# Performance work log

Hardware: AMD Instinct MI355X
Metric: run time of the kernel (lower is better)

The kernel has to match this reference:

```python
import math
import jax, jax.numpy as jnp
from jax import lax

D_MODEL = 1024
BATCH = 32
SEQ = 2048
DEPTH = 4

N_BRANCH = 4
BRANCH_WIDTH = 512
SSD_D_INNER = 512
SSD_HEADDIM = 64
SSD_HEADS = SSD_D_INNER // SSD_HEADDIM
SSD_GROUPS = 2
SSD_STATE = 128
SSD_CONV = 4
SSD_CHUNK = 128
SSD_XBC = SSD_D_INNER + 2 * SSD_GROUPS * SSD_STATE
GMLP_WIDTH = 512
GMLP_GROUPS = 4
GMLP_CHUNK = 128
MLA_HEADS = 4
MLA_Q_RANK = 384
MLA_KV_RANK = 128
MLA_NOPE = 128
MLA_ROPE = 64
MLA_V = 128
MLA_QK = MLA_NOPE + MLA_ROPE
ROPE_THETA = 10000.0
ATTN_BLOCK = 128
SC_WIDTH = 512
SC_KERNEL = 3
D_FF = 2816
NORM_EPS = 1e-6
IN_SIZES = (SSD_D_INNER, SSD_XBC, SSD_HEADS, 2 * GMLP_WIDTH, MLA_Q_RANK, MLA_KV_RANK, MLA_ROPE, 3 * SC_WIDTH, N_BRANCH * D_MODEL)
IN_TOTAL = sum(IN_SIZES)


F32 = jnp.float32


def rms_norm(x, w):
    x32 = x.astype(F32)
    y = x32 * lax.rsqrt(jnp.mean(x32 * x32, axis=-1, keepdims=True) + NORM_EPS)
    return (y * w.astype(F32)).astype(x.dtype)


def split_cols(x, sizes):
    out = []
    off = 0
    for s in sizes:
        out.append(x[..., off:off + s])
        off += s
    return out


def causal_dwconv(x, w):
    K = w.shape[0]
    L = x.shape[1]
    xp = jnp.pad(x, ((0, 0), (K - 1, 0), (0, 0)))
    out = xp[:, 0:L] * w[0]
    for k in range(1, K):
        out = out + xp[:, k:k + L] * w[k]
    return out


def swiglu(h, w_gu, w_down):
    g, u = jnp.split(h @ w_gu, 2, axis=-1)
    return (jax.nn.silu(g) * u) @ w_down


def apply_rope(x, cos, sin):
    x1, x2 = jnp.split(x.astype(F32), 2, axis=-1)
    out = jnp.concatenate([x1 * cos - x2 * sin, x2 * cos + x1 * sin], axis=-1)
    return out.astype(x.dtype)


def ssd_chunked_scan(xh, dt, A, Bg, Cg):
    b, L, H, P = xh.shape
    G, N = Bg.shape[2], Bg.shape[3]
    R = H // G
    Q = SSD_CHUNK
    c = L // Q
    dtc = dt.reshape(b, c, Q, G, R)
    a_cs = jnp.cumsum(dtc * A.reshape(G, R), axis=2)
    xdt = xh.astype(F32).reshape(b, c, Q, G, R, P) * dtc[..., None]
    Bc = Bg.astype(F32).reshape(b, c, Q, G, N)
    Cc = Cg.astype(F32).reshape(b, c, Q, G, N)
    causal = jnp.tril(jnp.ones((Q, Q), bool))[None, None, :, :, None, None]
    seg = a_cs[:, :, :, None] - a_cs[:, :, None, :]
    decay_in = jnp.exp(jnp.where(causal, seg, -jnp.inf))
    cb = jnp.einsum('bctgn,bcsgn->bctsg', Cc, Bc)
    y_diag = jnp.einsum('bctsgr,bcsgrp->bctgrp', cb[..., None] * decay_in, xdt)
    decay_out = jnp.exp(a_cs[:, :, -1:] - a_cs)
    states = jnp.einsum('bcsgn,bcsgrp->bcgrpn', Bc, xdt * decay_out[..., None])
    a_tot = a_cs[:, :, -1]

    def step(h, inp):
        a_c, s_c = inp
        return jnp.exp(a_c)[..., None, None] * h + s_c, h

    h0 = jnp.zeros((b, G, R, P, N), F32)
    _, prev = lax.scan(step, h0, (jnp.moveaxis(a_tot, 1, 0), jnp.moveaxis(states, 1, 0)))
    prev = jnp.moveaxis(prev, 0, 1)
    y_off = jnp.einsum('bctgn,bcgrpn->bctgrp', Cc, prev) * jnp.exp(a_cs)[..., None]
    return (y_diag + y_off).reshape(b, L, H, P).astype(xh.dtype)


def ssd_branch(z, xbc_raw, dt_raw, conv_w, conv_b, dt_bias, a_log, d_skip, norm_w):
    b, L, _ = z.shape
    xbc = jax.nn.silu(causal_dwconv(xbc_raw, conv_w) + conv_b)
    xs, Bm, Cm = split_cols(xbc, (SSD_D_INNER, SSD_GROUPS * SSD_STATE, SSD_GROUPS * SSD_STATE))
    dt = jax.nn.softplus(dt_raw.astype(F32) + dt_bias.astype(F32))
    A = -jnp.exp(a_log.astype(F32))
    xh = xs.reshape(b, L, SSD_HEADS, SSD_HEADDIM)
    y = ssd_chunked_scan(xh, dt, A,
                         Bm.reshape(b, L, SSD_GROUPS, SSD_STATE),
                         Cm.reshape(b, L, SSD_GROUPS, SSD_STATE))
    y = y + d_skip[:, None] * xh
    y = y.reshape(b, L, SSD_D_INNER) * jax.nn.silu(z)
    y = rms_norm(y.reshape(b, L, SSD_GROUPS, SSD_D_INNER // SSD_GROUPS),
                 norm_w.reshape(SSD_GROUPS, SSD_D_INNER // SSD_GROUPS))
    return y.reshape(b, L, SSD_D_INNER)


def gmlp_branch(uv_raw, v_norm, w_s, b_s):
    b, L, _ = uv_raw.shape
    Q = GMLP_CHUNK
    c = L // Q
    dg = GMLP_WIDTH // GMLP_GROUPS
    u, v = jnp.split(jax.nn.gelu(uv_raw, approximate=False), 2, axis=-1)
    v = rms_norm(v, v_norm).reshape(b, c, Q, GMLP_GROUPS, dg)
    w_causal = w_s * jnp.tril(jnp.ones((Q, Q), w_s.dtype))
    sv = jnp.einsum('gts,bcsgd->bctgd', w_causal, v) + b_s.T[:, :, None]
    return u * sv.reshape(b, L, GMLP_WIDTH)


def causal_block_attention(q, k, v, scale):
    b, L, H, dq = q.shape
    nblk = L // ATTN_BLOCK
    qb = jnp.swapaxes(q.reshape(b, nblk, ATTN_BLOCK, H, dq), 0, 1)
    key_pos = jnp.arange(L)

    def one_block(args):
        q_blk, i = args
        s = jnp.einsum('bqhd,bkhd->bhqk', q_blk, k).astype(F32) * scale
        q_pos = i * ATTN_BLOCK + jnp.arange(ATTN_BLOCK)
        mask = key_pos[None, :] <= q_pos[:, None]
        p = jax.nn.softmax(jnp.where(mask, s, -jnp.inf), axis=-1)
        return jnp.einsum('bhqk,bkhd->bqhd', p.astype(v.dtype), v)

    out = lax.map(one_block, (qb, jnp.arange(nblk)))
    return jnp.swapaxes(out, 0, 1).reshape(b, L, H, v.shape[-1])


def mla_branch(q_lat, kv_lat, k_pe, cos, sin, q_norm, w_qb, kv_norm, w_kvb, qk_q, qk_k):
    b, L, _ = q_lat.shape
    H = MLA_HEADS
    q = (rms_norm(q_lat, q_norm) @ w_qb).reshape(b, L, H, MLA_QK)
    kv = (rms_norm(kv_lat, kv_norm) @ w_kvb).reshape(b, L, H, MLA_NOPE + MLA_V)
    k_nope, v = kv[..., :MLA_NOPE], kv[..., MLA_NOPE:]
    k = jnp.concatenate([k_nope, jnp.broadcast_to(k_pe[:, :, None, :], (b, L, H, MLA_ROPE))], axis=-1)
    q = rms_norm(q, qk_q)
    k = rms_norm(k, qk_k)
    q = jnp.concatenate([q[..., :MLA_NOPE], apply_rope(q[..., MLA_NOPE:], cos, sin)], axis=-1)
    k = jnp.concatenate([k[..., :MLA_NOPE], apply_rope(k[..., MLA_NOPE:], cos, sin)], axis=-1)
    o = causal_block_attention(q, k, v, MLA_QK ** -0.5)
    return o.reshape(b, L, H * MLA_V)


def short_conv_branch(sc_raw, conv_w):
    bg, cg, xin = jnp.split(sc_raw, 3, axis=-1)
    return bg * causal_dwconv(cg * xin, conv_w)


def hybrid_mixer(h, cos, sin, w_in, ssd_conv_w, ssd_conv_b, ssd_dt_bias, ssd_a_log, ssd_d, ssd_norm,
                 gmlp_v_norm, gmlp_w_s, gmlp_b_s, mla_q_norm, mla_w_qb, mla_kv_norm, mla_w_kvb,
                 mla_qk_q, mla_qk_k, sc_conv_w, w_branch, w_out):
    b, L, _ = h.shape
    proj = h @ w_in
    z, xbc, dt_raw, uv, q_lat, kv_lat, k_pe, sc, gates = split_cols(proj, IN_SIZES)
    y_a = ssd_branch(z, xbc, dt_raw, ssd_conv_w, ssd_conv_b, ssd_dt_bias, ssd_a_log, ssd_d, ssd_norm)
    y_b = gmlp_branch(uv, gmlp_v_norm, gmlp_w_s, gmlp_b_s)
    y_c = mla_branch(q_lat, kv_lat, k_pe, cos, sin, mla_q_norm, mla_w_qb, mla_kv_norm, mla_w_kvb, mla_qk_q, mla_qk_k)
    y_d = short_conv_branch(sc, sc_conv_w)
    br = jnp.stack([y_a, y_b, y_c, y_d], axis=2)
    per = jnp.einsum('blnd,nde->blne', br, w_branch)
    gate = jax.nn.sigmoid(gates.reshape(b, L, N_BRANCH, D_MODEL))
    return jnp.sum(gate * per, axis=2) @ w_out


def setup_inputs(seed: int = 0) -> dict:
    key = jax.random.key(seed)
    ks = jax.random.split(key, 32)

    def nrm(k, shape, scale):
        return jax.random.normal(k, shape, F32) * scale

    def gain(k, shape):
        return 1.0 + 0.02 * jax.random.normal(k, shape, F32)

    dt0 = jnp.exp(jax.random.uniform(ks[9], (DEPTH, SSD_HEADS), F32, math.log(1e-3), math.log(1e-1)))
    return {
        "x": nrm(ks[0], (BATCH, SEQ, D_MODEL), 1.0),
        "positions": jnp.arange(SEQ, dtype=jnp.int32)[None, :] + jax.random.randint(ks[1], (BATCH, 1), 0, SEQ, dtype=jnp.int32),
        "ffn1_norm": gain(ks[2], (DEPTH, D_MODEL)),
        "ffn1_w_gu": nrm(ks[3], (DEPTH, D_MODEL, 2 * D_FF), D_MODEL ** -0.5),
        "ffn1_w_down": nrm(ks[4], (DEPTH, D_FF, D_MODEL), D_FF ** -0.5),
        "mix_norm": gain(ks[5], (DEPTH, D_MODEL)),
        "w_in": nrm(ks[6], (DEPTH, D_MODEL, IN_TOTAL), D_MODEL ** -0.5),
        "ssd_conv_w": nrm(ks[7], (DEPTH, SSD_CONV, SSD_XBC), SSD_CONV ** -0.5),
        "ssd_conv_b": nrm(ks[8], (DEPTH, SSD_XBC), 0.02),
        "ssd_dt_bias": dt0 + jnp.log(-jnp.expm1(-dt0)),
        "ssd_a_log": jnp.log(jax.random.uniform(ks[10], (DEPTH, SSD_HEADS), F32, 1.0, 16.0)),
        "ssd_d": 1.0 + 0.1 * jax.random.normal(ks[11], (DEPTH, SSD_HEADS), F32),
        "ssd_norm": gain(ks[12], (DEPTH, SSD_D_INNER)),
        "gmlp_v_norm": gain(ks[13], (DEPTH, GMLP_WIDTH)),
        "gmlp_w_s": nrm(ks[14], (DEPTH, GMLP_GROUPS, GMLP_CHUNK, GMLP_CHUNK), GMLP_CHUNK ** -0.5),
        "gmlp_b_s": 1.0 + 0.02 * jax.random.normal(ks[15], (DEPTH, GMLP_GROUPS, GMLP_CHUNK), F32),
        "mla_q_norm": gain(ks[16], (DEPTH, MLA_Q_RANK)),
        "mla_w_qb": nrm(ks[17], (DEPTH, MLA_Q_RANK, MLA_HEADS * MLA_QK), MLA_Q_RANK ** -0.5),
        "mla_kv_norm": gain(ks[18], (DEPTH, MLA_KV_RANK)),
        "mla_w_kvb": nrm(ks[19], (DEPTH, MLA_KV_RANK, MLA_HEADS * (MLA_NOPE + MLA_V)), MLA_KV_RANK ** -0.5),
        "mla_qk_q": gain(ks[20], (DEPTH, MLA_QK)),
        "mla_qk_k": gain(ks[21], (DEPTH, MLA_QK)),
        "sc_conv_w": nrm(ks[22], (DEPTH, SC_KERNEL, SC_WIDTH), SC_KERNEL ** -0.5),
        "w_branch": nrm(ks[23], (DEPTH, N_BRANCH, BRANCH_WIDTH, D_MODEL), BRANCH_WIDTH ** -0.5),
        "w_out": nrm(ks[24], (DEPTH, D_MODEL, D_MODEL), D_MODEL ** -0.5),
        "ffn2_norm": gain(ks[25], (DEPTH, D_MODEL)),
        "ffn2_w_gu": nrm(ks[26], (DEPTH, D_MODEL, 2 * D_FF), D_MODEL ** -0.5),
        "ffn2_w_down": nrm(ks[27], (DEPTH, D_FF, D_MODEL), D_FF ** -0.5),
    }


def reference(x, positions, ffn1_norm, ffn1_w_gu, ffn1_w_down, mix_norm, w_in, ssd_conv_w, ssd_conv_b,
              ssd_dt_bias, ssd_a_log, ssd_d, ssd_norm, gmlp_v_norm, gmlp_w_s, gmlp_b_s, mla_q_norm,
              mla_w_qb, mla_kv_norm, mla_w_kvb, mla_qk_q, mla_qk_k, sc_conv_w, w_branch, w_out,
              ffn2_norm, ffn2_w_gu, ffn2_w_down):
    inv_freq = ROPE_THETA ** (-jnp.arange(0, MLA_ROPE, 2, dtype=F32) / MLA_ROPE)
    ang = positions.astype(F32)[..., None] * inv_freq
    cos = jnp.cos(ang)[:, :, None, :]
    sin = jnp.sin(ang)[:, :, None, :]
# ... rest of the reference not shown
```

## Files before the change

### kernel.hip

```cpp
#include <hip/hip_runtime.h>
#include <hip/hip_cooperative_groups.h>
#include <cstdio>
namespace cg = cooperative_groups;

#ifndef PROBE
#define PROBE 0
#endif
#define REP(bit) _Pragma("unroll 1") for (int rep_ = 0; rep_ < ((PROBE & (bit)) ? 2 : 1); ++rep_)
#ifndef MULTI_LAUNCH
#define MULTI_LAUNCH 0
#endif

__device__ __forceinline__ int tid_now() { int t = threadIdx.x; asm volatile("" : "+v"(t)); return t; }
__device__ __forceinline__ int wg_now() { int t = blockIdx.x; asm volatile("" : "+s"(t)); return t; }
__device__ __forceinline__ int nwg_now() { int t = gridDim.x; asm volatile("" : "+s"(t)); return t; }
namespace pg8 {
#define PG8_LAS __attribute__((address_space(3)))
typedef unsigned short bf16_t;
typedef short bf16x8 __attribute__((ext_vector_type(8)));
typedef float f32x4 __attribute__((ext_vector_type(4)));
typedef unsigned u32x4 __attribute__((ext_vector_type(4)));
constexpr int BM = 256, BK = 64, HALF = 128, HTB = HALF * BK * 2  , STAGE_BYTES = 8 * HTB, NXCD = 8, WGM = 8;

__host__ __device__ __forceinline__ int lds_byte(int r, int c) { const int st = (r >> 4) * 2 + (c >> 5), rr = r & 15, cc = c & 31, ob = rr * 64 + cc * 2; return st * 1024 + (ob ^ (((ob >> 9) & 1) << 5)); }
// ... 189 lines not shown
            asm volatile("s_waitcnt vmcnt(0)" ::: "memory");
        }
    }
    __syncthreads();
}


#define MFMA32(a, b, c) __builtin_amdgcn_mfma_f32_32x32x16_bf16((a), (b), (c), 0, 0, 0)

constexpr int T_ALL = 65536, SEQ = 2048, NGRP = 4, TG = 16384, BPG = 8, PLD = 4864;
constexpr float EPS = 1e-6f;
constexpr size_t SZ_GU = (size_t)5632 * 1024 * 2, SZ_D = (size_t)1024 * 2816 * 2;
constexpr size_t O_WGU1 = 0, O_WD1 = O_WGU1 + SZ_GU, O_WGU2 = O_WD1 + SZ_D, O_WD2 = O_WGU2 + SZ_GU, O_WIN = O_WD2 + SZ_D;
constexpr size_t O_WGATE = O_WIN + (size_t)4864 * 1024 * 2, O_WBR = O_WGATE + (size_t)4096 * 1024 * 2, O_WOUT = O_WBR + (size_t)4 * 1024 * 512 * 2;
constexpr size_t O_WQB = O_WOUT + (size_t)1024 * 1024 * 2, O_WKVB = O_WQB + (size_t)768 * 384 * 2, O_XN = O_WKVB + (size_t)1024 * 256 * 2;
constexpr size_t O_R0 = O_XN + (size_t)T_ALL * 1024 * 2;
constexpr size_t O_H = O_R0;
constexpr size_t O_PROJ = O_R0, O_XBCC = O_PROJ + (size_t)TG * PLD * 2, O_DTB = O_XBCC + (size_t)TG * 1024 * 2, O_AQ = O_DTB + (size_t)TG * 16 * 4;
constexpr size_t O_AKV = O_AQ + (size_t)TG * 384 * 2, O_QRAW = O_AKV + (size_t)TG * 256 * 2, O_KVRAW = O_QRAW + (size_t)TG * 768 * 2;
constexpr size_t O_QF = O_KVRAW + (size_t)TG * 1024 * 2, O_KF = O_QF + (size_t)TG * 768 * 2, O_VT = O_KF + (size_t)TG * 768 * 2;
constexpr size_t O_YRAW = O_VT + (size_t)TG * 512 * 2, O_YA = O_YRAW + (size_t)TG * 512 * 4;
constexpr size_t O_PB = O_YA + (size_t)4 * TG * 512 * 2, O_MIXB = O_PB + (size_t)4 * TG * 1024 * 2;
constexpr size_t O_ST = O_MIXB + (size_t)TG * 1024 * 2, O_ATOT = O_ST + (size_t)BPG * 16 * 8 * 8192 * 4;
constexpr size_t O_BAR = O_ATOT + 4096;
constexpr size_t O_CS = O_BAR + (size_t)XCD_BAR_WORDS * 4 + 256 - ((size_t)XCD_BAR_WORDS * 4) % 256;
constexpr size_t O_SSQ = O_CS + (size_t)T_ALL * 32 * 8;
constexpr size_t O_END = O_SSQ + (size_t)3 * T_ALL * 16 * 4;
constexpr size_t O_END_H = O_H + (size_t)T_ALL * 2816 * 2;
constexpr size_t WS_NEED = O_END > O_END_H ? O_END : O_END_H;
constexpr int LDS_BYTES = 147456;

struct Params { const float* in[28]; float* out; unsigned char* ws; int only_phase; int pad; };

DI unsigned pk2(float a, float b) { f32x2 v = {a, b}; return __builtin_bit_cast(unsigned, __builtin_convertvector(v, bf16v2)); }
DI bf16_t f2bf(float a) { return (bf16_t)(pk2(a, 0.f) & 0xffffu); }
DI float bf2f(bf16_t b) { return __uint_as_float(((unsigned)b) << 16); }
DI float bflo(unsigned u) { return __uint_as_float(u << 16); }
DI float bfhi(unsigned u) { return __uint_as_float(u & 0xffff0000u); }
#define UNPACK8(v, f) do { f[0] = bflo(v.x); f[1] = bfhi(v.x); f[2] = bflo(v.y); f[3] = bfhi(v.y); f[4] = bflo(v.z); f[5] = bfhi(v.z); f[6] = bflo(v.w); f[7] = bfhi(v.w); } while (0)
#define PACK8(f) ((u32x4){pk2(f[0], f[1]), pk2(f[2], f[3]), pk2(f[4], f[5]), pk2(f[6], f[7])})
DI float wave_sum(float v) {
#pragma unroll
    for (int o = 1; o < 64; o <<= 1) v += __shfl_xor(v, o);
    return v;
}
DI float silu_f(float x) { return x * __builtin_amdgcn_rcpf(1.f + __builtin_amdgcn_exp2f(-1.4426950408889634f * x)); }
DI float sigmoid_f(float x) { return __builtin_amdgcn_rcpf(1.f + __builtin_amdgcn_exp2f(-1.4426950408889634f * x)); }
DI float gelu_f(float x) { return 0.5f * x * (1.f + erff(x * 0.70710678118654752f)); }
DI int crow(int i, int h) { return (i & 3) + 8 * (i >> 2) + 4 * h; }
DI void rows_rstd(const float* ssq, int row0, int fq, float (&rs)[2][4]) {
    f32x4 q[2][4];
#pragma unroll
    for (int ai = 0; ai < 2; ++ai)
#pragma unroll
        for (int m = 0; m < 4; ++m) q[ai][m] = ((const f32x4*)(ssq + (size_t)(row0 + ai * 128 + m * 16) * 16))[fq];
#pragma unroll
    for (int ai = 0; ai < 2; ++ai)
#pragma unroll
        for (int m = 0; m < 4; ++m) { float t = (q[ai][m][0] + q[ai][m][1]) + (q[ai][m][2] + q[ai][m][3]); t += __shfl_xor(t, 16); t += __shfl_xor(t, 32);
            rs[ai][m] = rsqrtf(t * (1.f / 1024.f) + EPS); }
}
struct EpiStore {
    static constexpr bool PERM = true, AFTER_DRAIN = false;
    bf16_t* O; int ldc; int pnmask; const float* ssq;
    DI void operator()(const f32x4 (&acc)[2][2][4][2], const pg8::Unit& u, int wr, int wc, int fr, int fq) const {
        const int row0 = u.pm * 256 + wr * 64 + fr, col0 = (u.pn & pnmask) * 256 + wc * 32 + 8 * fq;
        float rsv[2][4];
        if (ssq) rows_rstd(ssq, row0, fq, rsv);
        else {
#pragma unroll
            for (int ai = 0; ai < 2; ++ai)
// ... 201 lines not shown
            for (int j = 0; j < 8; ++j) { const float cur = fc[j] * fx[j]; o[j] = fb[j] * (w[0][j] * p1[j] + w[1][j] * p2[j] + w[2][j] * cur); p1[j] = p2[j]; p2[j] = cur; }
            *(u32x4*)(yd + (size_t)(tl0 + tt) * 512 + c8) = PACK8(o);
        }
    }
    const int gwave = gtid >> 6, ngw = gthreads >> 6, lane = tidn & 63;
    const float* qn = p.in[16] + l * 384; const float* kn = p.in[18] + l * 128;
    for (int tl = gwave; tl < TG; tl += ngw) {
        const bf16_t* pr = proj + (size_t)tl * PLD;
        const u32x4 v = *(const u32x4*)(pr + 2568 + lane * 8); float f[8]; UNPACK8(v, f);
        float ss = 0.f;
#pragma unroll
        for (int j = 0; j < 8; ++j) ss += f[j] * f[j];
        const float ssq = wave_sum(lane < 48 ? ss : 0.f), ssk = wave_sum(lane >= 48 ? ss : 0.f);
        if (lane < 48) {
            const float rstd = rsqrtf(ssq * (1.f / 384.f) + EPS);
#pragma unroll
            for (int j = 0; j < 8; ++j) f[j] *= rstd * qn[lane * 8 + j];
            *(u32x4*)(aq + (size_t)tl * 384 + lane * 8) = PACK8(f);
        } else {
            const float rstd = rsqrtf(ssk * (1.f / 128.f) + EPS);
#pragma unroll
            for (int j = 0; j < 8; ++j) f[j] *= rstd * kn[(lane - 48) * 8 + j];
            *(u32x4*)(akv + (size_t)tl * 256 + (lane - 48) * 8) = PACK8(f);
            *(u32x4*)(akv + (size_t)tl * 256 + 128 + (lane - 48) * 8) = (u32x4){0u, 0u, 0u, 0u};
        }
        if (lane < 8) {
            const float xr = bf2f(pr[1536 + lane]) + p.in[9][l * 8 + lane];
            const float dt = xr > 20.f ? xr : log1pf(expf(xr));
            const float A = -expf(p.in[10][l * 8 + lane]);
            dtb[(size_t)tl * 16 + lane] = dt; dtb[(size_t)tl * 16 + 8 + lane] = dt * A;
        }
    }
}

DI void rope_table(const Params& p, f32x2* CS) {
    const int* pos = (const int*)p.in[1];
    const int tidn = tid_now();
    for (int idx = wg_now() * 512 + tidn; idx < T_ALL * 32; idx += nwg_now() * 512) {
        const float invf = exp2f(-(float)(idx & 31) * (13.287712379549449f / 32.f));
        const float ang = (float)pos[idx >> 5] * invf;
        CS[idx] = (f32x2){cosf(ang), sinf(ang)};
    }
}
DI void prep2_unit(const Params& p, int l, int g, const bf16_t* proj, const bf16_t* qraw, const bf16_t* kvraw, const f32x2* CS, bf16_t* Qf, bf16_t* Kf, bf16_t* Vt, int bl, int tile, LAS unsigned char* lds) {
    const int tid = tid_now(), wave = tid >> 6, lane = tid & 63;
    const float* wq = p.in[20] + l * 192; const float* wk = p.in[21] + l * 192;
    const float qscale = 0.07216878364870322f * 1.4426950408889634f;
// ... 228 lines not shown
#pragma unroll
        for (int j = 0; j < 8; ++j) d[j * SP] = f2bf(f[j] * w);
    }
    __syncthreads();
    const int hl = wave >> 1, pb = wave & 1;
    f32x16 acc[4];
#pragma unroll
    for (int nb = 0; nb < 4; ++nb)
#pragma unroll
        for (int i = 0; i < 16; ++i) acc[nb][i] = 0.f;
#pragma unroll
    for (int k = 0; k < 8; ++k) {
        const bf16x8 a = *(const LAS bf16x8*)(XT + (hl * 64 + pb * 32 + r31) * SP + k * 16 + 8 * hh);
#pragma unroll
        for (int nb = 0; nb < 4; ++nb) { const bf16x8 b = *(const LAS bf16x8*)(BT + (nb * 32 + r31) * SP + k * 16 + 8 * hh); acc[nb] = MFMA32(a, b, acc[nb]); }
    }
    float* so = ST + (((size_t)bl * 16 + c) * 8 + grp * 4 + hl) * 8192;
#pragma unroll
    for (int nb = 0; nb < 4; ++nb)
#pragma unroll
        for (int i = 0; i < 16; ++i) so[(pb * 32 + crow(i, hh)) * 128 + nb * 32 + r31] = acc[nb][i];
    __syncthreads();
}
DI void ssd_scan(float* ST, const float* ATOT) {
    const int tidn = tid_now();
    for (int idx = wg_now() * 512 + tidn; idx < 64 * 2048; idx += nwg_now() * 512) {
        const int bh = idx >> 11, e4 = idx & 2047, bl = bh >> 3, head = bh & 7;
        float* base = ST + ((size_t)bl * 16 * 8 + head) * 8192 + e4 * 4;
        f32x4 s[16];
#pragma unroll
        for (int c = 0; c < 16; ++c) s[c] = *(const f32x4*)(base + (size_t)c * 8 * 8192);
        f32x4 run = {0.f, 0.f, 0.f, 0.f};
#pragma unroll
        for (int c = 0; c < 16; ++c) { const float ea = __expf(ATOT[(bl * 16 + c) * 8 + head]); *(f32x4*)(base + (size_t)c * 8 * 8192) = run; run = run * ea + s[c]; }
    }
}
DI void ssd_out_unit(const Params& p, int l, const bf16_t* proj, const bf16_t* xbcc, const float* dtb, const float* ST, float* yraw, int bl, int c, int pair, LAS unsigned char* lds, LAS float* RS, int first) {
    const int tid = tid_now(), wave = tid >> 6, lane = tid & 63, r31 = lane & 31, hh = lane >> 5;
    LAS bf16_t* CL = (LAS bf16_t*)lds; LAS bf16_t* BL = (LAS bf16_t*)(lds + 34816); LAS bf16_t* XT = (LAS bf16_t*)(lds + 69632); LAS bf16_t* PV = (LAS bf16_t*)(lds + 104448);
    LAS float* ACS = (LAS float*)(lds + 139264); LAS float* DTL = (LAS float*)(lds + 140288); LAS float* OUT = (LAS float*)lds;
    const int grp = pair >> 1; const size_t row0 = (size_t)bl * SEQ + c * 128;
    if (wave < 2) {
        const int h = pair * 2 + wave;
        const float d0 = dtb[(row0 + lane) * 16 + h], d1 = dtb[(row0 + 64 + lane) * 16 + h];
        float v0 = dtb[(row0 + lane) * 16 + 8 + h], v1 = dtb[(row0 + 64 + lane) * 16 + 8 + h];
        scan128(v0, v1, lane);
        ACS[wave * 128 + lane] = v0; ACS[wave * 128 + 64 + lane] = v1; DTL[wave * 128 + lane] = d0; DTL[wave * 128 + 64 + lane] = d1;
    }
    __syncthreads();
#pragma unroll
    for (int i = 0; i < 4; ++i) {
        const int ch = tid + 512 * i, s = ch >> 4, n8 = (ch & 15) * 8;
        const bf16_t* xr = xbcc + (row0 + s) * 1024;
        *(LAS u32x4*)(CL + s * SP + n8) = *(const u32x4*)(xr + 768 + grp * 128 + n8);
        *(LAS u32x4*)(BL + s * SP + n8) = *(const u32x4*)(xr + 512 + grp * 128 + n8);
        const u32x4 v = *(const u32x4*)(xr + pair * 128 + n8); float f[8]; UNPACK8(v, f);
        const float w = DTL[(n8 >> 6) * 128 + s];
        LAS bf16_t* d = XT + n8 * SP + s;
#pragma unroll
        for (int j = 0; j < 8; ++j) d[j * SP] = f2bf(f[j] * w);
        const float* sp = ST + (((size_t)bl * 16 + c) * 8 + pair * 2) * 8192 + (size_t)s * 128 + n8;
        const f32x4 a = *(const f32x4*)sp, b = *(const f32x4*)(sp + 4);
        *(LAS u32x4*)(PV + s * SP + n8) = (u32x4){pk2(a[0], a[1]), pk2(a[2], a[3]), pk2(b[0], b[1]), pk2(b[2], b[3])};
    }
    __syncthreads();
    const int tb = wave >> 1, hl = wave & 1;
    f32x16 acc[2];
#pragma unroll
    for (int pb = 0; pb < 2; ++pb)
#pragma unroll
        for (int i = 0; i < 16; ++i) acc[pb][i] = 0.f;
    const LAS bf16_t* crw = CL + (tb * 32 + r31) * SP + 8 * hh;
#pragma unroll
    for (int k = 0; k < 8; ++k) {
        const bf16x8 b = *(const LAS bf16x8*)(crw + k * 16);
#pragma unroll
        for (int pb = 0; pb < 2; ++pb) { const bf16x8 a = *(const LAS bf16x8*)(PV + (hl * 64 + pb * 32 + r31) * SP + k * 16 + 8 * hh); acc[pb] = MFMA32(a, b, acc[pb]); }
    }
    const float at = ACS[hl * 128 + tb * 32 + r31], eat = __expf(at);
#pragma unroll
    for (int pb = 0; pb < 2; ++pb)
#pragma unroll
        for (int i = 0; i < 16; ++i) acc[pb][i] *= eat;
#pragma unroll 1
    for (int sb = 0; sb <= tb; ++sb) {
        f32x16 cbt;
#pragma unroll
        for (int i = 0; i < 16; ++i) cbt[i] = 0.f;
#pragma unroll
        for (int k = 0; k < 8; ++k) {
            const bf16x8 a = *(const LAS bf16x8*)(BL + (sb * 32 + r31) * SP + k * 16 + 8 * hh);
            const bf16x8 b = *(const LAS bf16x8*)(crw + k * 16);
            cbt = MFMA32(a, b, cbt);
        }
#pragma unroll
        for (int i = 0; i < 16; ++i) {
            const int sl = crow(i, hh); const float as = ACS[hl * 128 + sb * 32 + sl];
            const float mv = cbt[i] * __expf(fminf(at - as, 0.f));
            cbt[i] = (sb == tb && sl > r31) ? 0.f : mv;
        }
#pragma unroll
        for (int ks = 0; ks < 2; ++ks) {
            u32x4 w; w.x = pk2(cbt[8 * ks], cbt[8 * ks + 1]); w.y = pk2(cbt[8 * ks + 2], cbt[8 * ks + 3]); w.z = pk2(cbt[8 * ks + 4], cbt[8 * ks + 5]); w.w = pk2(cbt[8 * ks + 6], cbt[8 * ks + 7]);
            const bf16x8 pfr = __builtin_bit_cast(bf16x8, w);
#pragma unroll
            for (int pb = 0; pb < 2; ++pb) {
                const LAS bf16_t* vp = XT + (hl * 64 + pb * 32 + r31) * SP + sb * 32 + 16 * ks + 4 * hh;
                const s16x4 lo = *(const LAS s16x4*)vp, hi = *(const LAS s16x4*)(vp + 8);
                const bf16x8 a = __builtin_shufflevector(lo, hi, 0, 1, 2, 3, 4, 5, 6, 7);
                acc[pb] = MFMA32(a, pfr, acc[pb]);
            }
        }
    }
    __syncthreads();
#pragma unroll
    for (int pb = 0; pb < 2; ++pb)
#pragma unroll
        for (int i = 0; i < 16; ++i) OUT[(tb * 32 + r31) * 132 + hl * 64 + pb * 32 + crow(i, hh)] = acc[pb][i];
    __syncthreads();
#pragma unroll
    for (int i = 0; i < 4; ++i) {
        const int it = tid + 512 * i, t = it >> 4, c8 = (it & 15) * 8;
        const f32x4 y0 = *(const LAS f32x4*)(OUT + t * 132 + c8), y1 = *(const LAS f32x4*)(OUT + t * 132 + c8 + 4);
        const u32x4 xv = *(const u32x4*)(xbcc + (row0 + t) * 1024 + pair * 128 + c8), zv = *(const u32x4*)(proj + (row0 + t) * PLD + pair * 128 + c8);
        float fx[8], fz[8]; UNPACK8(xv, fx); UNPACK8(zv, fz);
        const float Dh = p.in[11][l * 8 + pair * 2 + (c8 >> 6)];
        f32x4 o0, o1;
#pragma unroll
        for (int j = 0; j < 4; ++j) { o0[j] = (y0[j] + Dh * fx[j]) * silu_f(fz[j]); o1[j] = (y1[j] + Dh * fx[4 + j]) * silu_f(fz[4 + j]); }
        float* op = yraw + (row0 + t) * 512 + pair * 128 + c8; *(f32x4*)op = o0; *(f32x4*)(op + 4) = o1;
        float ss = 0.f;
#pragma unroll
        for (int j = 0; j < 4; ++j) ss += o0[j] * o0[j] + o1[j] * o1[j];
        ss += __shfl_xor(ss, 1); ss += __shfl_xor(ss, 2); ss += __shfl_xor(ss, 4); ss += __shfl_xor(ss, 8);
        if ((tid & 15) == 0) RS[t] = first ? ss : RS[t] + ss;
    }
    __syncthreads();
}
DI void ssd_out_grp(const Params& p, int l, const bf16_t* proj, const bf16_t* xbcc, const float* dtb, const float* ST, float* yraw, bf16_t* ya, int bl, int c, int grp, LAS unsigned char* lds) {
    LAS float* RS = (LAS float*)(lds + 141312);
    ssd_out_unit(p, l, proj, xbcc, dtb, ST, yraw, bl, c, grp * 2, lds, RS, 1);
    ssd_out_unit(p, l, proj, xbcc, dtb, ST, yraw, bl, c, grp * 2 + 1, lds, RS, 0);
    const int tid = tid_now(); const size_t row0 = (size_t)bl * SEQ + c * 128;
    const float* nw = p.in[12] + l * 512 + grp * 256;
#pragma unroll
    for (int i = 0; i < 8; ++i) {
        const int it = tid + 512 * i, t = it >> 5, c8 = (it & 31) * 8;
        const float* yr = yraw + (row0 + t) * 512 + grp * 256 + c8;
        const f32x4 a = *(const f32x4*)yr, b = *(const f32x4*)(yr + 4), w0 = *(const f32x4*)(nw + c8), w1 = *(const f32x4*)(nw + c8 + 4);
        const float rstd = rsqrtf(RS[t] * (1.f / 256.f) + EPS);
        *(u32x4*)(ya + (row0 + t) * 512 + grp * 256 + c8) = (u32x4){pk2(a[0] * rstd * w0[0], a[1] * rstd * w0[1]), pk2(a[2] * rstd * w0[2], a[3] * rstd * w0[3]),
                                                                      pk2(b[0] * rstd * w1[0], b[1] * rstd * w1[1]), pk2(b[2] * rstd * w1[2], b[3] * rstd * w1[3])};
    }
    __syncthreads();
}
#if MULTI_LAUNCH
#define RUNPH(x) ((x) == p.only_phase)
#define GSYNC() do {} while (0)
#else
#define RUNPH(x) true
#define GSYNC() do { xcd_barrier(xb); if (PROBE & 1) xcd_barrier(xb); } while (0)
#endif
#define PH_BEGIN if (RUNPH(ph)) { unsigned char* ws = p.ws; float* X = p.out; asm volatile("" : "+s"(ws), "+s"(X)); const int wg = wg_now(), nwg = nwg_now();
#define PH_END } ++ph; GSYNC();
__global__ void __launch_bounds__(512) mega(Params p) {
    extern __shared__ __attribute__((aligned(16))) unsigned char smem[];
    LAS unsigned char* lds = (LAS unsigned char*)smem;
#if !MULTI_LAUNCH
    cg::grid_group grid = cg::this_grid();
    volatile LAS unsigned* xst = (volatile LAS unsigned*)(lds + LDS_BYTES - 16);
    if (threadIdx.x == 0) { xst[0] = 0u; xst[1] = 0u; }
    __syncthreads();
    const XcdBarrier xb = xcd_barrier_post((unsigned*)(p.ws + O_BAR), xst);
    grid.sync();
#endif
#define XN ((bf16_t*)(ws + O_XN))
#define SSQ0 ((float*)(ws + O_SSQ))
#define SSQ1 (SSQ0 + (size_t)T_ALL * 16)
#define SSQ2 (SSQ0 + (size_t)2 * T_ALL * 16)
#define H ((bf16_t*)(ws + O_H))
#define PROJ ((bf16_t*)(ws + O_PROJ))
#define XBCC ((bf16_t*)(ws + O_XBCC))
#define ST ((float*)(ws + O_ST))
#define ATOT ((float*)(ws + O_ATOT))
#define DTB ((float*)(ws + O_DTB))
#define AQ ((bf16_t*)(ws + O_AQ))
#define AKV ((bf16_t*)(ws + O_AKV))
#define QRAW ((bf16_t*)(ws + O_QRAW))
#define KVRAW ((bf16_t*)(ws + O_KVRAW))
#define QF ((bf16_t*)(ws + O_QF))
#define KF ((bf16_t*)(ws + O_KF))
#define VT ((bf16_t*)(ws + O_VT))
#define YRAW ((float*)(ws + O_YRAW))
#define YA ((bf16_t*)(ws + O_YA))
#define YB (YA + (size_t)TG * 512)
#define YC (YA + (size_t)2 * TG * 512)
#define YD (YA + (size_t)3 * TG * 512)
#define CS ((f32x2*)(ws + O_CS))
#define PB ((bf16_t*)(ws + O_PB))
#define MIXB ((bf16_t*)(ws + O_MIXB))
#define WIN ((const bf16_t*)(ws + O_WIN))
#define WGATE ((const bf16_t*)(ws + O_WGATE))
#define WBR ((const bf16_t*)(ws + O_WBR))
#define WOUT ((const bf16_t*)(ws + O_WOUT))
#define WQB ((const bf16_t*)(ws + O_WQB))
#define WKVB ((const bf16_t*)(ws + O_WKVB))
#define XNg (XN + (size_t)g * TG * 1024)
// ... 19 lines not shown
            if (f == 0) {
#pragma unroll 1
                for (int g = 0; g < NGRP; ++g) {
                    PH_BEGIN
                        EpiStore e{PROJ, PLD, 0x7fffffff, SSQ1 + (size_t)g * TG * 16};
#pragma unroll 1
                        for (int rep = 0; rep < ((PROBE & 8) ? 2 : 1); ++rep) run_gemm(lds, XNg, WIN, TG, 4864, 1024, e);
                    PH_END
                    PH_BEGIN
                        REP(4) prep1(p, l, PROJ, XBCC, DTB, AQ, AKV, YD);
                    PH_END
                    PH_BEGIN
                        REP(64) {
                        { EpiStore e{QRAW, 768, 0x7fffffff, nullptr}; run_gemm(lds, AQ, WQB, TG, 768, 384, e); }
                        { EpiStore e{KVRAW, 1024, 0x7fffffff, nullptr}; run_gemm(lds, AKV, WKVB, TG, 1024, 256, e); }
#pragma unroll 1
                        for (int u = wg; u < 256; u += nwg) {
                            ssd_states_unit(XBCC, DTB, ST, ATOT, u >> 5, (u >> 1) & 15, u & 1, lds);
                        }
                        }
                    PH_END
                    PH_BEGIN
                        REP(4) for (int u = wg; u < 256; u += nwg) prep2_unit(p, l, g, PROJ, QRAW, KVRAW, CS, QF, KF, VT, u >> 5, u & 31, lds);
                        ssd_scan(ST, ATOT);
                    PH_END
                    PH_BEGIN
#pragma unroll 1
                        for (int rep = 0; rep < ((PROBE & 2) ? 2 : 1); ++rep)
#pragma unroll 1
                        for (int slot = wg; slot < 256; slot += nwg) {
                            if (slot < 128) { const int bh = slot >> 2, pr = slot & 3;
                                attn_unit(QF, KF, VT, YC, bh, 7 - pr, lds); attn_unit(QF, KF, VT, YC, bh, pr, lds); }
                            else { const int sl = slot - 128;
#pragma unroll 1
                                for (int k = 0; k < 2; ++k) { const int u = sl * 2 + k; ssd_out_grp(p, l, PROJ, XBCC, DTB, ST, YRAW, YA, u >> 5, (u >> 1) & 15, u & 1, lds); }
                                gmlp_unit(p, l, PROJ, YB, sl >> 4, sl & 15, lds); }
                        }
                    PH_END
                    PH_BEGIN
                        EpiStore e{PB, 1024, 3, nullptr}; pg8::Gemm gm{YA, WBR, 4 * TG, 4096, 512}; BranchOrder S; S.G = nwg; S.c = wg;
                        REP(128) pg8::gemm_phase<EpiStore, BranchOrder>(lds, gm, S, e);
                    PH_END
                    PH_BEGIN
                        EpiMerge e{PB, MIXB, SSQ1 + (size_t)g * TG * 16}; REP(128) run_gemm(lds, XNg, WGATE, TG, 4096, 1024, e);
                    PH_END
                    PH_BEGIN
                        EpiRes e{XNg, SSQ2 + (size_t)g * TG * 16, nullptr, 1.0f}; run_gemm(lds, MIXB, WOUT, TG, 1024, 1024, e);
                    PH_END
                }
            }
        }
    }
}

constexpr int N_PHASES = 4 * (1 + 2 + 4 * 8 + 2);

extern "C" void kernel_launch(void* const* d_in, const int* in_sizes, int n_in, void* d_out, int out_size, void* d_ws, size_t ws_size, hipStream_t stream) {
    static int grid_blocks = 0;
    if (!grid_blocks) {
        if (n_in != 28 || ws_size < WS_NEED) { fprintf(stderr, "kernel_launch: need 28 inputs and %zu bytes of workspace (got %d, %zu)\n", (size_t)WS_NEED, n_in, ws_size); grid_blocks = -1; return; }
        if (hipFuncSetAttribute((const void*)mega, hipFuncAttributeMaxDynamicSharedMemorySize, LDS_BYTES) != hipSuccess) { fprintf(stderr, "kernel_launch: hipFuncSetAttribute failed\n"); grid_blocks = -1; return; }
        int dev = 0, cus = 0, per_cu = 0;
        hipGetDevice(&dev); hipDeviceGetAttribute(&cus, hipDeviceAttributeMultiprocessorCount, dev);
        hipOccupancyMaxActiveBlocksPerMultiprocessor(&per_cu, mega, 512, LDS_BYTES);
        if (per_cu < 1) { fprintf(stderr, "kernel_launch: occupancy query returned %d\n", per_cu); per_cu = 1; }
        (void)hipGetLastError();
        grid_blocks = cus * per_cu;
    }
    if (grid_blocks < 0) return;
    Params p{};
    for (int i = 0; i < 28; ++i) p.in[i] = (const float*)d_in[i];
    p.out = (float*)d_out; p.ws = (unsigned char*)d_ws; p.only_phase = -1; p.pad = 0;
#if MULTI_LAUNCH
    for (int ph = 0; ph < N_PHASES; ++ph) { p.only_phase = ph; hipLaunchKernelGGL(mega, dim3(grid_blocks), dim3(512), LDS_BYTES, stream, p); }
#else
    if (hipMemsetAsync((unsigned char*)d_ws + O_BAR, 0, (size_t)XCD_BAR_WORDS * 4, stream) != hipSuccess) { fprintf(stderr, "kernel_launch: memset of barrier words failed\n"); return; }
    void* args[] = {&p};
    hipError_t e = hipLaunchCooperativeKernel((void*)mega, dim3(grid_blocks), dim3(512), args, LDS_BYTES, stream);
    if (e != hipSuccess) fprintf(stderr, "cooperative launch failed: %s (grid %d)\n", hipGetErrorString(e), grid_blocks);
#endif
}
```

Measured before the change: 23.77 ms.

## Dynamically schedule mixer-branch units via atomic work queue and bf16 SSD states

Replaces the static slot split of the attention, SSD-output and gMLP units with a global atomic work counter per layer and group. Work items are ordered so the heaviest causal attention chunks are handed out first, which is meant to reduce load imbalance across workgroups. The SSD scan now writes inter-chunk states as packed bf16 into a separate buffer, and the two head pairs of one group share a single load of B/C into LDS. GELU switches to a polynomial erf approximation. The atomic counters add to the zeroed barrier region, and the bf16 states lose some precision.

```diff
diff --git a/kernel.hip b/kernel.hip
--- a/kernel.hip
+++ b/kernel.hip
@@ -235,8 +235,11 @@
 constexpr size_t O_YRAW = O_VT + (size_t)TG * 512 * 2, O_YA = O_YRAW + (size_t)TG * 512 * 4;
 constexpr size_t O_PB = O_YA + (size_t)4 * TG * 512 * 2, O_MIXB = O_PB + (size_t)4 * TG * 1024 * 2;
 constexpr size_t O_ST = O_MIXB + (size_t)TG * 1024 * 2, O_ATOT = O_ST + (size_t)BPG * 16 * 8 * 8192 * 4;
-constexpr size_t O_BAR = O_ATOT + 4096;
-constexpr size_t O_CS = O_BAR + (size_t)XCD_BAR_WORDS * 4 + 256 - ((size_t)XCD_BAR_WORDS * 4) % 256;
+constexpr size_t O_STB = O_ATOT + 4096;
+constexpr size_t O_BAR = O_STB + (size_t)BPG * 16 * 8 * 8192 * 2;
+constexpr size_t O_WQ = O_BAR + (size_t)XCD_BAR_WORDS * 4;
+constexpr size_t ZERO_BYTES = (size_t)XCD_BAR_WORDS * 4 + 256;
+constexpr size_t O_CS = O_WQ + 256 + 256 - ((size_t)XCD_BAR_WORDS * 4) % 256;
 constexpr size_t O_SSQ = O_CS + (size_t)T_ALL * 32 * 8;
 constexpr size_t O_END = O_SSQ + (size_t)3 * T_ALL * 16 * 4;
 constexpr size_t O_END_H = O_H + (size_t)T_ALL * 2816 * 2;
@@ -259,7 +262,12 @@
 }
 DI float silu_f(float x) { return x * __builtin_amdgcn_rcpf(1.f + __builtin_amdgcn_exp2f(-1.4426950408889634f * x)); }
 DI float sigmoid_f(float x) { return __builtin_amdgcn_rcpf(1.f + __builtin_amdgcn_exp2f(-1.4426950408889634f * x)); }
-DI float gelu_f(float x) { return 0.5f * x * (1.f + erff(x * 0.70710678118654752f)); }
+DI float gelu_f(float v) {
+    const float t = __builtin_amdgcn_rcpf(fabsf(v) * 0.2316418882f + 1.0f);
+    float q = t * 0.5307027145f + (-0.7265760135f); q = q * t + 0.7107068705f; q = q * t + (-0.142248368f); q = q * t + 0.127414796f; q = q * t;
+    const float m = v * (q * __builtin_amdgcn_exp2f(v * v * (-0.72134752044f)));
+    return v < 0.f ? m : v - m;
+}
 DI int crow(int i, int h) { return (i & 3) + 8 * (i >> 2) + 4 * h; }
 DI void rows_rstd(const float* ssq, int row0, int fq, float (&rs)[2][4]) {
     f32x4 q[2][4];
@@ -507,7 +515,7 @@
 #pragma unroll
             for (int j = 0; j < 8; ++j) f[j] *= rstd * kn[(lane - 48) * 8 + j];
             *(u32x4*)(akv + (size_t)tl * 256 + (lane - 48) * 8) = PACK8(f);
-            *(u32x4*)(akv + (size_t)tl * 256 + 128 + (lane - 48) * 8) = (u32x4){0u, 0u, 0u, 0u};
+            { unsigned z = 0u; asm volatile("" : "+v"(z)); *(u32x4*)(akv + (size_t)tl * 256 + 128 + (lane - 48) * 8) = (u32x4){z, z, z, z}; }
         }
         if (lane < 8) {
             const float xr = bf2f(pr[1536 + lane]) + p.in[9][l * 8 + lane];
@@ -782,126 +790,127 @@
         for (int i = 0; i < 16; ++i) so[(pb * 32 + crow(i, hh)) * 128 + nb * 32 + r31] = acc[nb][i];
     __syncthreads();
 }
-DI void ssd_scan(float* ST, const float* ATOT) {
+DI void ssd_scan(const float* ST, bf16_t* STB, const float* ATOT) {
     const int tidn = tid_now();
     for (int idx = wg_now() * 512 + tidn; idx < 64 * 2048; idx += nwg_now() * 512) {
         const int bh = idx >> 11, e4 = idx & 2047, bl = bh >> 3, head = bh & 7;
-        float* base = ST + ((size_t)bl * 16 * 8 + head) * 8192 + e4 * 4;
-        f32x4 s[16];
-#pragma unroll
-        for (int c = 0; c < 16; ++c) s[c] = *(const f32x4*)(base + (size_t)c * 8 * 8192);
+        const size_t off = ((size_t)bl * 16 * 8 + head) * 8192 + e4 * 4;
+        f32x4 sv[16];
+#pragma unroll
+        for (int c = 0; c < 16; ++c) sv[c] = *(const f32x4*)(ST + off + (size_t)c * 8 * 8192);
         f32x4 run = {0.f, 0.f, 0.f, 0.f};
 #pragma unroll
-        for (int c = 0; c < 16; ++c) { const float ea = __expf(ATOT[(bl * 16 + c) * 8 + head]); *(f32x4*)(base + (size_t)c * 8 * 8192) = run; run = run * ea + s[c]; }
-    }
-}
-DI void ssd_out_unit(const Params& p, int l, const bf16_t* proj, const bf16_t* xbcc, const float* dtb, const float* ST, float* yraw, int bl, int c, int pair, LAS unsigned char* lds, LAS float* RS, int first) {
+        for (int c = 0; c < 16; ++c) { const float ea = __expf(ATOT[(bl * 16 + c) * 8 + head]);
+            *(u32x2*)(STB + off + (size_t)c * 8 * 8192) = (u32x2){pk2(run[0], run[1]), pk2(run[2], run[3])}; run = run * ea + sv[c]; }
+    }
+}
+DI void ssd_out_grp(const Params& p, int l, const bf16_t* proj, const bf16_t* xbcc, const float* dtb, const bf16_t* STB, float* yraw, bf16_t* ya, int bl, int c, int grp, LAS unsigned char* lds) {
     const int tid = tid_now(), wave = tid >> 6, lane = tid & 63, r31 = lane & 31, hh = lane >> 5;
     LAS bf16_t* CL = (LAS bf16_t*)lds; LAS bf16_t* BL = (LAS bf16_t*)(lds + 34816); LAS bf16_t* XT = (LAS bf16_t*)(lds + 69632); LAS bf16_t* PV = (LAS bf16_t*)(lds + 104448);
-    LAS float* ACS = (LAS float*)(lds + 139264); LAS float* DTL = (LAS float*)(lds + 140288); LAS float* OUT = (LAS float*)lds;
-    const int grp = pair >> 1; const size_t row0 = (size_t)bl * SEQ + c * 128;
-    if (wave < 2) {
-        const int h = pair * 2 + wave;
-        const float d0 = dtb[(row0 + lane) * 16 + h], d1 = dtb[(row0 + 64 + lane) * 16 + h];
-        float v0 = dtb[(row0 + lane) * 16 + 8 + h], v1 = dtb[(row0 + 64 + lane) * 16 + 8 + h];
-        scan128(v0, v1, lane);
-        ACS[wave * 128 + lane] = v0; ACS[wave * 128 + 64 + lane] = v1; DTL[wave * 128 + lane] = d0; DTL[wave * 128 + 64 + lane] = d1;
-    }
-    __syncthreads();
+    LAS float* ACS = (LAS float*)(lds + 139264); LAS float* DTL = (LAS float*)(lds + 140288); LAS float* RS = (LAS float*)(lds + 141312); LAS float* OUT = (LAS float*)(lds + 69632);
+    const size_t row0 = (size_t)bl * SEQ + c * 128;
 #pragma unroll
     for (int i = 0; i < 4; ++i) {
         const int ch = tid + 512 * i, s = ch >> 4, n8 = (ch & 15) * 8;
         const bf16_t* xr = xbcc + (row0 + s) * 1024;
         *(LAS u32x4*)(CL + s * SP + n8) = *(const u32x4*)(xr + 768 + grp * 128 + n8);
         *(LAS u32x4*)(BL + s * SP + n8) = *(const u32x4*)(xr + 512 + grp * 128 + n8);
-        const u32x4 v = *(const u32x4*)(xr + pair * 128 + n8); float f[8]; UNPACK8(v, f);
-        const float w = DTL[(n8 >> 6) * 128 + s];
-        LAS bf16_t* d = XT + n8 * SP + s;
-#pragma unroll
-        for (int j = 0; j < 8; ++j) d[j * SP] = f2bf(f[j] * w);
-        const float* sp = ST + (((size_t)bl * 16 + c) * 8 + pair * 2) * 8192 + (size_t)s * 128 + n8;
-        const f32x4 a = *(const f32x4*)sp, b = *(const f32x4*)(sp + 4);
-        *(LAS u32x4*)(PV + s * SP + n8) = (u32x4){pk2(a[0], a[1]), pk2(a[2], a[3]), pk2(b[0], b[1]), pk2(b[2], b[3])};
-    }
-    __syncthreads();
-    const int tb = wave >> 1, hl = wave & 1;
-    f32x16 acc[2];
-#pragma unroll
-    for (int pb = 0; pb < 2; ++pb)
-#pragma unroll
-        for (int i = 0; i < 16; ++i) acc[pb][i] = 0.f;
-    const LAS bf16_t* crw = CL + (tb * 32 + r31) * SP + 8 * hh;
-#pragma unroll
-    for (int k = 0; k < 8; ++k) {
-        const bf16x8 b = *(const LAS bf16x8*)(crw + k * 16);
-#pragma unroll
-        for (int pb = 0; pb < 2; ++pb) { const bf16x8 a = *(const LAS bf16x8*)(PV + (hl * 64 + pb * 32 + r31) * SP + k * 16 + 8 * hh); acc[pb] = MFMA32(a, b, acc[pb]); }
-    }
-    const float at = ACS[hl * 128 + tb * 32 + r31], eat = __expf(at);
-#pragma unroll
-    for (int pb = 0; pb < 2; ++pb)
-#pragma unroll
-        for (int i = 0; i < 16; ++i) acc[pb][i] *= eat;
-#pragma unroll 1
-    for (int sb = 0; sb <= tb; ++sb) {
-        f32x16 cbt;
-#pragma unroll
-        for (int i = 0; i < 16; ++i) cbt[i] = 0.f;
+    }
+#pragma unroll 1
+    for (int pi = 0; pi < 2; ++pi) {
+        const int pair = grp * 2 + pi;
+        if (wave < 2) {
+            const int h = pair * 2 + wave;
+            const float d0 = dtb[(row0 + lane) * 16 + h], d1 = dtb[(row0 + 64 + lane) * 16 + h];
+            float v0 = dtb[(row0 + lane) * 16 + 8 + h], v1 = dtb[(row0 + 64 + lane) * 16 + 8 + h];
+            scan128(v0, v1, lane);
+            ACS[wave * 128 + lane] = v0; ACS[wave * 128 + 64 + lane] = v1; DTL[wave * 128 + lane] = d0; DTL[wave * 128 + 64 + lane] = d1;
+        }
+        __syncthreads();
+#pragma unroll
+        for (int i = 0; i < 4; ++i) {
+            const int ch = tid + 512 * i, s = ch >> 4, n8 = (ch & 15) * 8;
+            const u32x4 v = *(const u32x4*)(xbcc + (row0 + s) * 1024 + pair * 128 + n8); float f[8]; UNPACK8(v, f);
+            const float w = DTL[(n8 >> 6) * 128 + s];
+            LAS bf16_t* d = XT + n8 * SP + s;
+#pragma unroll
+            for (int j = 0; j < 8; ++j) d[j * SP] = f2bf(f[j] * w);
+            *(LAS u32x4*)(PV + s * SP + n8) = *(const u32x4*)(STB + (((size_t)bl * 16 + c) * 8 + pair * 2) * 8192 + (size_t)s * 128 + n8);
+        }
+        __syncthreads();
+        const int tb = wave >> 1, hl = wave & 1;
+        f32x16 acc[2];
+#pragma unroll
+        for (int pb = 0; pb < 2; ++pb)
+#pragma unroll
+            for (int i = 0; i < 16; ++i) acc[pb][i] = 0.f;
+        const LAS bf16_t* crw = CL + (tb * 32 + r31) * SP + 8 * hh;
 #pragma unroll
         for (int k = 0; k < 8; ++k) {
-            const bf16x8 a = *(const LAS bf16x8*)(BL + (sb * 32 + r31) * SP + k * 16 + 8 * hh);
             const bf16x8 b = *(const LAS bf16x8*)(crw + k * 16);
-            cbt = MFMA32(a, b, cbt);
-        }
-#pragma unroll
-        for (int i = 0; i < 16; ++i) {
-            const int sl = crow(i, hh); const float as = ACS[hl * 128 + sb * 32 + sl];
-            const float mv = cbt[i] * __expf(fminf(at - as, 0.f));
-            cbt[i] = (sb == tb && sl > r31) ? 0.f : mv;
-        }
-#pragma unroll
-        for (int ks = 0; ks < 2; ++ks) {
-            u32x4 w; w.x = pk2(cbt[8 * ks], cbt[8 * ks + 1]); w.y = pk2(cbt[8 * ks + 2], cbt[8 * ks + 3]); w.z = pk2(cbt[8 * ks + 4], cbt[8 * ks + 5]); w.w = pk2(cbt[8 * ks + 6], cbt[8 * ks + 7]);
-            const bf16x8 pfr = __builtin_bit_cast(bf16x8, w);
-#pragma unroll
-            for (int pb = 0; pb < 2; ++pb) {
-                const LAS bf16_t* vp = XT + (hl * 64 + pb * 32 + r31) * SP + sb * 32 + 16 * ks + 4 * hh;
-                const s16x4 lo = *(const LAS s16x4*)vp, hi = *(const LAS s16x4*)(vp + 8);
-                const bf16x8 a = __builtin_shufflevector(lo, hi, 0, 1, 2, 3, 4, 5, 6, 7);
-                acc[pb] = MFMA32(a, pfr, acc[pb]);
+#pragma unroll
+            for (int pb = 0; pb < 2; ++pb) { const bf16x8 a = *(const LAS bf16x8*)(PV + (hl * 64 + pb * 32 + r31) * SP + k * 16 + 8 * hh); acc[pb] = MFMA32(a, b, acc[pb]); }
+        }
+        const float at = ACS[hl * 128 + tb * 32 + r31], eat = __expf(at);
+#pragma unroll
+        for (int pb = 0; pb < 2; ++pb)
+#pragma unroll
+            for (int i = 0; i < 16; ++i) acc[pb][i] *= eat;
+#pragma unroll 1
+        for (int sb = 0; sb <= tb; ++sb) {
+            f32x16 cbt;
+#pragma unroll
+            for (int i = 0; i < 16; ++i) cbt[i] = 0.f;
+#pragma unroll
+            for (int k = 0; k < 8; ++k) {
+                const bf16x8 a = *(const LAS bf16x8*)(BL + (sb * 32 + r31) * SP + k * 16 + 8 * hh);
+                const bf16x8 b = *(const LAS bf16x8*)(crw + k * 16);
+                cbt = MFMA32(a, b, cbt);
             }
-        }
-    }
-    __syncthreads();
-#pragma unroll
-    for (int pb = 0; pb < 2; ++pb)
-#pragma unroll
-        for (int i = 0; i < 16; ++i) OUT[(tb * 32 + r31) * 132 + hl * 64 + pb * 32 + crow(i, hh)] = acc[pb][i];
-    __syncthreads();
-#pragma unroll
-    for (int i = 0; i < 4; ++i) {
-        const int it = tid + 512 * i, t = it >> 4, c8 = (it & 15) * 8;
-        const f32x4 y0 = *(const LAS f32x4*)(OUT + t * 132 + c8), y1 = *(const LAS f32x4*)(OUT + t * 132 + c8 + 4);
-        const u32x4 xv = *(const u32x4*)(xbcc + (row0 + t) * 1024 + pair * 128 + c8), zv = *(const u32x4*)(proj + (row0 + t) * PLD + pair * 128 + c8);
-        float fx[8], fz[8]; UNPACK8(xv, fx); UNPACK8(zv, fz);
-        const float Dh = p.in[11][l * 8 + pair * 2 + (c8 >> 6)];
-        f32x4 o0, o1;
-#pragma unroll
-        for (int j = 0; j < 4; ++j) { o0[j] = (y0[j] + Dh * fx[j]) * silu_f(fz[j]); o1[j] = (y1[j] + Dh * fx[4 + j]) * silu_f(fz[4 + j]); }
-        float* op = yraw + (row0 + t) * 512 + pair * 128 + c8; *(f32x4*)op = o0; *(f32x4*)(op + 4) = o1;
-        float ss = 0.f;
-#pragma unroll
-        for (int j = 0; j < 4; ++j) ss += o0[j] * o0[j] + o1[j] * o1[j];
-        ss += __shfl_xor(ss, 1); ss += __shfl_xor(ss, 2); ss += __shfl_xor(ss, 4); ss += __shfl_xor(ss, 8);
-        if ((tid & 15) == 0) RS[t] = first ? ss : RS[t] + ss;
-    }
-    __syncthreads();
-}
-DI void ssd_out_grp(const Params& p, int l, const bf16_t* proj, const bf16_t* xbcc, const float* dtb, const float* ST, float* yraw, bf16_t* ya, int bl, int c, int grp, LAS unsigned char* lds) {
-    LAS float* RS = (LAS float*)(lds + 141312);
-    ssd_out_unit(p, l, proj, xbcc, dtb, ST, yraw, bl, c, grp * 2, lds, RS, 1);
-    ssd_out_unit(p, l, proj, xbcc, dtb, ST, yraw, bl, c, grp * 2 + 1, lds, RS, 0);
-    const int tid = tid_now(); const size_t row0 = (size_t)bl * SEQ + c * 128;
+#pragma unroll
+            for (int i = 0; i < 16; ++i) {
+                const int sl = crow(i, hh); const float as = ACS[hl * 128 + sb * 32 + sl];
+                const float mv = cbt[i] * __expf(fminf(at - as, 0.f));
+                cbt[i] = (sb == tb && sl > r31) ? 0.f : mv;
+            }
+#pragma unroll
+            for (int ks = 0; ks < 2; ++ks) {
+                u32x4 w; w.x = pk2(cbt[8 * ks], cbt[8 * ks + 1]); w.y = pk2(cbt[8 * ks + 2], cbt[8 * ks + 3]); w.z = pk2(cbt[8 * ks + 4], cbt[8 * ks + 5]); w.w = pk2(cbt[8 * ks + 6], cbt[8 * ks + 7]);
+                const bf16x8 pfr = __builtin_bit_cast(bf16x8, w);
+#pragma unroll
+                for (int pb = 0; pb < 2; ++pb) {
+                    const LAS bf16_t* vp = XT + (hl * 64 + pb * 32 + r31) * SP + sb * 32 + 16 * ks + 4 * hh;
+                    const s16x4 lo = *(const LAS s16x4*)vp, hi = *(const LAS s16x4*)(vp + 8);
+                    const bf16x8 a = __builtin_shufflevector(lo, hi, 0, 1, 2, 3, 4, 5, 6, 7);
+                    acc[pb] = MFMA32(a, pfr, acc[pb]);
+                }
+            }
+        }
+        __syncthreads();
+#pragma unroll
+        for (int pb = 0; pb < 2; ++pb)
+#pragma unroll
+            for (int i = 0; i < 16; ++i) OUT[(tb * 32 + r31) * 132 + hl * 64 + pb * 32 + crow(i, hh)] = acc[pb][i];
+        __syncthreads();
+#pragma unroll
+        for (int i = 0; i < 4; ++i) {
+            const int it = tid + 512 * i, t = it >> 4, c8 = (it & 15) * 8;
+            const f32x4 y0 = *(const LAS f32x4*)(OUT + t * 132 + c8), y1 = *(const LAS f32x4*)(OUT + t * 132 + c8 + 4);
+            const u32x4 xv = *(const u32x4*)(xbcc + (row0 + t) * 1024 + pair * 128 + c8), zv = *(const u32x4*)(proj + (row0 + t) * PLD + pair * 128 + c8);
+            float fx[8], fz[8]; UNPACK8(xv, fx); UNPACK8(zv, fz);
+            const float Dh = p.in[11][l * 8 + pair * 2 + (c8 >> 6)];
+            f32x4 o0, o1;
+#pragma unroll
+            for (int j = 0; j < 4; ++j) { o0[j] = (y0[j] + Dh * fx[j]) * silu_f(fz[j]); o1[j] = (y1[j] + Dh * fx[4 + j]) * silu_f(fz[4 + j]); }
+            float* op = yraw + (row0 + t) * 512 + pair * 128 + c8; *(f32x4*)op = o0; *(f32x4*)(op + 4) = o1;
+            float ss = 0.f;
+#pragma unroll
+            for (int j = 0; j < 4; ++j) ss += o0[j] * o0[j] + o1[j] * o1[j];
+            ss += __shfl_xor(ss, 1); ss += __shfl_xor(ss, 2); ss += __shfl_xor(ss, 4); ss += __shfl_xor(ss, 8);
+            if ((tid & 15) == 0) RS[t] = pi == 0 ? ss : RS[t] + ss;
+        }
+        __syncthreads();
+    }
     const float* nw = p.in[12] + l * 512 + grp * 256;
 #pragma unroll
     for (int i = 0; i < 8; ++i) {
@@ -914,12 +923,13 @@
     }
     __syncthreads();
 }
+
 #if MULTI_LAUNCH
 #define RUNPH(x) ((x) == p.only_phase)
 #define GSYNC() do {} while (0)
 #else
 #define RUNPH(x) true
-#define GSYNC() do { xcd_barrier(xb); if (PROBE & 1) xcd_barrier(xb); } while (0)
+#define GSYNC() do { XcdBarrier xb_; xb_.bar = (unsigned*)(p.ws + O_BAR); xb_.x = xb_xcc_id(); xb_.st = (volatile LAS unsigned*)(lds + LDS_BYTES - 16); xcd_barrier(xb_); if (PROBE & 1) xcd_barrier(xb_); } while (0)
 #endif
 #define PH_BEGIN if (RUNPH(ph)) { unsigned char* ws = p.ws; float* X = p.out; asm volatile("" : "+s"(ws), "+s"(X)); const int wg = wg_now(), nwg = nwg_now();
 #define PH_END } ++ph; GSYNC();
@@ -931,7 +941,7 @@
     volatile LAS unsigned* xst = (volatile LAS unsigned*)(lds + LDS_BYTES - 16);
     if (threadIdx.x == 0) { xst[0] = 0u; xst[1] = 0u; }
     __syncthreads();
-    const XcdBarrier xb = xcd_barrier_post((unsigned*)(p.ws + O_BAR), xst);
+    (void)xcd_barrier_post((unsigned*)(p.ws + O_BAR), xst);
     grid.sync();
 #endif
 #define XN ((bf16_t*)(ws + O_XN))
@@ -943,6 +953,7 @@
 #define XBCC ((bf16_t*)(ws + O_XBCC))
 #define ST ((float*)(ws + O_ST))
 #define ATOT ((float*)(ws + O_ATOT))
+#define STB ((bf16_t*)(ws + O_STB))
 #define DTB ((float*)(ws + O_DTB))
 #define AQ ((bf16_t*)(ws + O_AQ))
 #define AKV ((bf16_t*)(ws + O_AKV))
@@ -1008,19 +1019,24 @@
                     PH_END
                     PH_BEGIN
                         REP(4) for (int u = wg; u < 256; u += nwg) prep2_unit(p, l, g, PROJ, QRAW, KVRAW, CS, QF, KF, VT, u >> 5, u & 31, lds);
-                        ssd_scan(ST, ATOT);
+                        ssd_scan(ST, STB, ATOT);
                     PH_END
                     PH_BEGIN
-#pragma unroll 1
-                        for (int rep = 0; rep < ((PROBE & 2) ? 2 : 1); ++rep)
-#pragma unroll 1
-                        for (int slot = wg; slot < 256; slot += nwg) {
-                            if (slot < 128) { const int bh = slot >> 2, pr = slot & 3;
-                                attn_unit(QF, KF, VT, YC, bh, 7 - pr, lds); attn_unit(QF, KF, VT, YC, bh, pr, lds); }
-                            else { const int sl = slot - 128;
-#pragma unroll 1
-                                for (int k = 0; k < 2; ++k) { const int u = sl * 2 + k; ssd_out_grp(p, l, PROJ, XBCC, DTB, ST, YRAW, YA, u >> 5, (u >> 1) & 15, u & 1, lds); }
-                                gmlp_unit(p, l, PROJ, YB, sl >> 4, sl & 15, lds); }
+                        {
+                            unsigned* ctr = (unsigned*)(ws + O_WQ) + (l * 4 + g);
+                            volatile LAS unsigned* wq = (volatile LAS unsigned*)(lds + LDS_BYTES - 32);
+#pragma unroll 1
+                            for (;;) {
+                                __syncthreads();
+                                if (tid_now() == 0) *wq = atomicAdd(ctr, 1u);
+                                __syncthreads();
+                                const int u = (int)*wq;
+                                if (u >= 640) break;
+                                if (u < 64) attn_unit(QF, KF, VT, YC, u & 31, 7 - (u >> 5), lds);
+                                else if (u < 320) { const int k = u - 64; ssd_out_grp(p, l, PROJ, XBCC, DTB, STB, YRAW, YA, k >> 5, (k >> 1) & 15, k & 1, lds); }
+                                else if (u < 512) { const int k = u - 320; attn_unit(QF, KF, VT, YC, k & 31, 5 - (k >> 5), lds); }
+                                else { const int k = u - 512; gmlp_unit(p, l, PROJ, YB, k >> 4, k & 15, lds); }
+                            }
                         }
                     PH_END
                     PH_BEGIN
@@ -1060,7 +1076,7 @@
 #if MULTI_LAUNCH
     for (int ph = 0; ph < N_PHASES; ++ph) { p.only_phase = ph; hipLaunchKernelGGL(mega, dim3(grid_blocks), dim3(512), LDS_BYTES, stream, p); }
 #else
-    if (hipMemsetAsync((unsigned char*)d_ws + O_BAR, 0, (size_t)XCD_BAR_WORDS * 4, stream) != hipSuccess) { fprintf(stderr, "kernel_launch: memset of barrier words failed\n"); return; }
+    if (hipMemsetAsync((unsigned char*)d_ws + O_BAR, 0, ZERO_BYTES, stream) != hipSuccess) { fprintf(stderr, "kernel_launch: memset of barrier words failed\n"); return; }
     void* args[] = {&p};
     hipError_t e = hipLaunchCooperativeKernel((void*)mega, dim3(grid_blocks), dim3(512), args, LDS_BYTES, stream);
     if (e != hipSuccess) fprintf(stderr, "cooperative launch failed: %s (grid %d)\n", hipGetErrorString(e), grid_blocks);
```

New measurement: 23.37 ms. About the same (-1.7%).
